# Kernel optimization log

Measured on AMD Instinct MI355X. Metric: run time of the kernel, lower is better.

## Reference

```python
"""Hybrid bidirectional encoder block (1 layer) with adaLN conditioning.

Per layer (pre-RMSNorm, adaLN shift/scale/gate from the per-sequence vector c):
  1. half-step SwiGLU FFN (macaron, residual weight 1/2)
  2. parallel head-group token mixing: ONE combined input projection whose columns
     are partitioned between
       A) short gated convolution group: y = B * conv3(C * x_in), centred depthwise conv
       B) bidirectional RWKV-7 time mixing group: forward + backward generalized
          delta-rule scans with data-dependent vector decay and in-context learning rate,
          separate decay / learning-rate parameters per direction, summed,
     outputs concatenated over head groups into ONE output projection
  3. half-step SwiGLU FFN (macaron, residual weight 1/2)
then a final adaLN-modulated RMSNorm.

Inputs: x (BATCH, SEQ, D_MODEL) float32, c (BATCH, D_MODEL) float32, plus weights.
Output: (BATCH, SEQ, D_MODEL).
"""
import jax, jax.numpy as jnp
from jax import lax

D_MODEL = 1024
BATCH = 4
SEQ = 8192
DEPTH = 1

D_MIX = D_MODEL
D_CONV = D_MIX // 2
CONV_WIDTH = 3
D_RWKV = D_MIX - D_CONV
RWKV_HEAD = 64
RWKV_HEADS = D_RWKV // RWKV_HEAD
DECAY_LORA = 64
AAA_LORA = 64
GATE_LORA = 128
N_DIR = 2
D_FF = 2816
N_LAYER_MOD = 9
RMS_EPS = 1e-6
GN_EPS = 64e-5
L2_EPS = 1e-12
MACARON = 0.5
RWKV_COLS = 3 * D_RWKV + DECAY_LORA + AAA_LORA + GATE_LORA
W_IN_COLS = 3 * D_CONV + RWKV_COLS


def rmsnorm(x, g):
    xf = x.astype(jnp.float32)
    y = xf * lax.rsqrt(jnp.mean(xf * xf, axis=-1, keepdims=True) + RMS_EPS)
    return (y * g.astype(jnp.float32)).astype(x.dtype)


def modulate(x, g, shift, scale):
    return rmsnorm(x, g) * (1.0 + scale[:, None, :]) + shift[:, None, :]


def swiglu(h, w_gate, w_up, w_down):
    a = jnp.einsum('btd,df->btf', h, w_gate)
    b = jnp.einsum('btd,df->btf', h, w_up)
    return jnp.einsum('btf,fd->btd', jax.nn.silu(a) * b, w_down)


def short_conv(u, conv_w, conv_b):
    C = u.shape[-1]
    rhs = conv_w.reshape(CONV_WIDTH, 1, C)
    pad = (CONV_WIDTH - 1) // 2
    y = lax.conv_general_dilated(u, rhs, window_strides=(1,), padding=((pad, pad),),
                                 dimension_numbers=('NWC', 'WIO', 'NWC'),
                                 feature_group_count=C)
    return y + conv_b


def centred_token_shift(u, mu):
    prev = jnp.pad(u, ((0, 0), (1, 0), (0, 0)))[:, :-1]
    nxt = jnp.pad(u, ((0, 0), (0, 1), (0, 0)))[:, 1:]
    return u + mu * (0.5 * (prev + nxt) - u)


def _heads(t):
    return t.reshape(t.shape[:-1] + (RWKV_HEADS, RWKV_HEAD))


def _dir_shared(t):
    s = jnp.stack([t, jnp.flip(t, axis=1)], axis=0)
    return jnp.moveaxis(s, 2, 0)


def _dir_own(t):
    s = jnp.stack([t[0], jnp.flip(t[1], axis=1)], axis=0)
    return jnp.moveaxis(s, 2, 0)


def _rwkv7_step(S, inp):
    r_t, w_t, k_t, v_t, kk_t, kka_t = inp
    sa = jnp.einsum('dbhvk,dbhk->dbhv', S, kk_t)
    S = (S * w_t[..., None, :] - sa[..., None] * kka_t[..., None, :]
         + v_t[..., None] * k_t[..., None, :])
    y = jnp.einsum('dbhvk,dbhk->dbhv', S, r_t)
    return S, y


def rwkv7_bidir(u, mu, w0, w_up, a0, a_up, g_up, k_k, k_a, r_k, gn_w, gn_b):
    f32 = jnp.float32
    Bsz, T, _ = u.shape
    u = centred_token_shift(u, mu)
    s1, s2, s3 = D_RWKV, 2 * D_RWKV, 3 * D_RWKV
    s4, s5 = s3 + DECAY_LORA, s3 + DECAY_LORA + AAA_LORA
    r, k, v, xw, xa, xg = jnp.split(u, [s1, s2, s3, s4, s5], axis=-1)
    r, k, v = r.astype(f32), k.astype(f32), v.astype(f32)
    z = w0.astype(f32)[:, None, None, :] + jnp.einsum(
        'btl,dlc->dbtc', jnp.tanh(xw), w_up).astype(f32)
    w = jnp.exp(-jnp.exp(-jax.nn.softplus(-z) - 0.5))
    a = jax.nn.sigmoid(a0.astype(f32)[:, None, None, :] + jnp.einsum(
        'btl,dlc->dbtc', xa, a_up).astype(f32))
    g = jnp.einsum('btl,lc->btc', jax.nn.sigmoid(xg), g_up).astype(f32)
    kk = _heads(k * k_k.astype(f32))
    kk = kk * lax.rsqrt(jnp.sum(kk * kk, axis=-1, keepdims=True) + L2_EPS)
    k_d = k[None] * (1.0 + (a - 1.0) * k_a.astype(f32))
    a_h, k_dh = _heads(a), _heads(k_d)
    r_h, v_h = _heads(r), _heads(v)
    xs = (_dir_shared(r_h), _dir_own(_heads(w)), _dir_own(k_dh), _dir_shared(v_h),
          _dir_shared(kk), _dir_own(kk[None] * a_h))
    S0 = jnp.zeros((N_DIR, Bsz, RWKV_HEADS, RWKV_HEAD, RWKV_HEAD), f32)
    _, ys = lax.scan(_rwkv7_step, S0, xs)
    ys = jnp.moveaxis(ys, 0, 2)
    y = ys[0] + jnp.flip(ys[1], axis=1)
    mean = jnp.mean(y, axis=-1, keepdims=True)
    var = jnp.mean(jnp.square(y - mean), axis=-1, keepdims=True)
    y = ((y - mean) * lax.rsqrt(var + GN_EPS)).reshape(Bsz, T, D_RWKV)
    y = y * gn_w.astype(f32) + gn_b.astype(f32)
    bonus = jnp.sum(r_h[None] * k_dh * _heads(r_k.astype(f32)), axis=(0, -1))[..., None] * v_h
    y = (y + bonus.reshape(Bsz, T, D_RWKV)) * g
    return y.astype(u.dtype)


def setup_inputs(seed: int = 0) -> dict:
    key = jax.random.key(seed)
    ks = iter(jax.random.split(key, 40))
    nrm = lambda shape, s: jax.random.normal(next(ks), shape, jnp.float32) * s
    L, D, F = DEPTH, D_MODEL, D_FF
    gain = lambda shape: 1.0 + nrm(shape, 0.02)
    return {
        "x": nrm((BATCH, SEQ, D), 1.0),
        "c": nrm((BATCH, D), 1.0),
        "ada_w": nrm((L, D, N_LAYER_MOD * D), 0.5 * D ** -0.5),
        "ada_b": nrm((L, N_LAYER_MOD * D), 0.02),
        "ffn1_norm": gain((L, D)),
        "ffn1_w_gate": nrm((L, D, F), D ** -0.5),
        "ffn1_w_up": nrm((L, D, F), D ** -0.5),
        "ffn1_w_down": nrm((L, F, D), F ** -0.5),
        "mix_norm": gain((L, D)),
        "w_in": nrm((L, D, W_IN_COLS), D ** -0.5),
        "conv_w": nrm((L, CONV_WIDTH, D_CONV), CONV_WIDTH ** -0.5),
        "conv_b": nrm((L, D_CONV), 0.02),
        "rwkv_mu": jax.random.uniform(next(ks), (L, RWKV_COLS), jnp.float32),
        "rwkv_w0": jax.random.uniform(next(ks), (L, N_DIR, D_RWKV), jnp.float32, -6.0, 1.0),
        "rwkv_w_up": nrm((L, N_DIR, DECAY_LORA, D_RWKV), 0.1 * DECAY_LORA ** -0.5),
        "rwkv_a0": nrm((L, N_DIR, D_RWKV), 0.1),
        "rwkv_a_up": nrm((L, N_DIR, AAA_LORA, D_RWKV), 0.1 * AAA_LORA ** -0.5),
        "rwkv_g_up": nrm((L, GATE_LORA, D_RWKV), GATE_LORA ** -0.5),
        "rwkv_k_k": 0.85 + nrm((L, D_RWKV), 0.02),
        "rwkv_k_a": 1.0 + nrm((L, D_RWKV), 0.02),
        "rwkv_r_k": nrm((L, D_RWKV), 0.1),
        "rwkv_gn_w": gain((L, D_RWKV)),
        "rwkv_gn_b": nrm((L, D_RWKV), 0.02),
        "w_out": nrm((L, D_MIX, D), D_MIX ** -0.5),
        "ffn2_norm": gain((L, D)),
        "ffn2_w_gate": nrm((L, D, F), D ** -0.5),
        "ffn2_w_up": nrm((L, D, F), D ** -0.5),
        "ffn2_w_down": nrm((L, F, D), F ** -0.5),
        "final_ada_w": nrm((D, 2 * D), 0.5 * D ** -0.5),
        "final_ada_b": nrm((2 * D,), 0.02),
        "final_norm": gain((D,)),
    }


def reference(x, c, ada_w, ada_b, ffn1_norm, ffn1_w_gate, ffn1_w_up, ffn1_w_down,
              mix_norm, w_in, conv_w, conv_b, rwkv_mu, rwkv_w0, rwkv_w_up, rwkv_a0,
              rwkv_a_up, rwkv_g_up, rwkv_k_k, rwkv_k_a, rwkv_r_k, rwkv_gn_w, rwkv_gn_b,
              w_out, ffn2_norm, ffn2_w_gate, ffn2_w_up, ffn2_w_down,
              final_ada_w, final_ada_b, final_norm):
    c_act = jax.nn.silu(c)
    for l in range(DEPTH):
        mod = jnp.einsum('bd,dm->bm', c_act, ada_w[l]) + ada_b[l]
        sh1, sc1, gt1, sh2, sc2, gt2, sh3, sc3, gt3 = jnp.split(mod, N_LAYER_MOD, axis=-1)
        h = modulate(x, ffn1_norm[l], sh1, sc1)
        x = x + MACARON * gt1[:, None, :] * swiglu(h, ffn1_w_gate[l], ffn1_w_up[l], ffn1_w_down[l])
        h = modulate(x, mix_norm[l], sh2, sc2)
        proj = jnp.einsum('btd,dk->btk', h, w_in[l])
        cb, cc, cx, ru = jnp.split(proj, [D_CONV, 2 * D_CONV, 3 * D_CONV], axis=-1)
        y_conv = cb * short_conv(cc * cx, conv_w[l], conv_b[l])
        y_rwkv = rwkv7_bidir(ru, rwkv_mu[l], rwkv_w0[l], rwkv_w_up[l], rwkv_a0[l],
                             rwkv_a_up[l], rwkv_g_up[l], rwkv_k_k[l], rwkv_k_a[l],
                             rwkv_r_k[l], rwkv_gn_w[l], rwkv_gn_b[l])
        y = jnp.einsum('btk,kd->btd', jnp.concatenate([y_conv, y_rwkv], axis=-1), w_out[l])
        x = x + gt2[:, None, :] * y
        h = modulate(x, ffn2_norm[l], sh3, sc3)
        x = x + MACARON * gt3[:, None, :] * swiglu(h, ffn2_w_gate[l], ffn2_w_up[l], ffn2_w_down[l])
    fmod = jnp.einsum('bd,dm->bm', c_act, final_ada_w) + final_ada_b
    fsh, fsc = jnp.split(fmod, 2, axis=-1)
    return modulate(x, final_norm, fsh, fsc)
```

## Files before the change

### kernel.hip

```cpp
#include <hip/hip_runtime.h>
#include <hip/hip_cooperative_groups.h>
#include <cstdio>
namespace cg = cooperative_groups;
namespace pg8 {
#define PG8_LAS __attribute__((address_space(3)))
typedef unsigned short bf16_t;
typedef short bf16x8 __attribute__((ext_vector_type(8)));
typedef float f32x4 __attribute__((ext_vector_type(4)));
typedef unsigned u32x4 __attribute__((ext_vector_type(4)));
constexpr int BM = 256, BK = 64, HALF = 128, HTB = HALF * BK * 2  , STAGE_BYTES = 8 * HTB, NXCD = 8, WGM = 8;

__host__ __device__ __forceinline__ int lds_byte(int r, int c) { const int st = (r >> 4) * 2 + (c >> 5), rr = r & 15, cc = c & 31, ob = rr * 64 + cc * 2; return st * 1024 + (ob ^ (((ob >> 9) & 1) << 5)); }
__host__ __device__ __forceinline__ void stage_rc(int b, int& R, int& C) { const int st = b / 1024, sb = b % 1024, swz = sb ^ (((sb >> 9) & 1) << 5); R = (st >> 1) * 16 + swz / 64; C = (st & 1) * 32 + (swz % 64) / 2; }
__host__ __device__ __forceinline__ int perm32(int rho) { const int n = rho >> 4, i = rho & 15; return 8 * (i >> 2) + 4 * n + (i & 3); }

struct Unit { int pm, pn; };
struct Gemm { const bf16_t* A; const bf16_t* Bt; int M, N, K; };

struct StaticOrder {
    int nM, nN, nwg, G, c;
    __host__ __device__ void init(int M, int N, int G_, int c_) { nM = M / BM; nN = N / BM; nwg = nM * nN; G = G_; c = c_; }
    __host__ __device__ bool next(int i, Unit& u) const {
        const long L = (long)i * G + c; if (L >= nwg) return false;
        int wgid = (int)L; { const int q = nwg / NXCD, r = nwg % NXCD, xcd = wgid % NXCD, off = wgid / NXCD; wgid = (xcd < r ? xcd * (q + 1) : r * (q + 1) + (xcd - r) * q) + off; }
// ... 246 lines not shown
                    }
        }
    }
};
}

__device__ __forceinline__ float wave_sum64(float v) {
#pragma unroll
    for (int o = 32; o >= 1; o >>= 1) v += __shfl_xor(v, o);
    return v;
}
__device__ __forceinline__ float sum8(float v) { v += __shfl_xor(v, 1); v += __shfl_xor(v, 2); v += __shfl_xor(v, 4); return v; }

__device__ __forceinline__ void p0_prologue(const Params& p, LAS unsigned char* lds, const int tid) {
    unsigned char* ws = p.ws;
    LAS float* sc = (LAS float*)lds;
    LAS float* red = (LAS float*)(lds + 16384);
    {
        const float* c = p.in[1];
        for (int i = tid; i < 4096; i += NTHREADS) { const float v = c[i]; sc[i] = v * sigm(v); }
    }
    __syncthreads();
    for (int cb = blockIdx.x; cb < 176; cb += gridDim.x) {
        const int cc = tid & 63, dg = tid >> 6, col = cb * 64 + cc;
        const float* W; const float* bias; float* dst; int ld, jc;
        if (col < 9216) { W = p.in[2]; bias = p.in[3]; dst = (float*)(ws + WS_MOD); ld = 9216; jc = col; }
        else { W = p.in[28]; bias = p.in[29]; dst = (float*)(ws + WS_FMOD); ld = 2048; jc = col - 9216; }
        float a0 = 0.f, a1 = 0.f, a2 = 0.f, a3 = 0.f;
        const float* wp = W + (size_t)(dg * 128) * ld + jc;
#pragma unroll 8
        for (int d = 0; d < 128; ++d) {
            const float w = wp[(size_t)d * ld]; const int dd = dg * 128 + d;
            a0 += sc[dd] * w; a1 += sc[1024 + dd] * w; a2 += sc[2048 + dd] * w; a3 += sc[3072 + dd] * w;
        }
        red[(dg * 64 + cc) * 4 + 0] = a0; red[(dg * 64 + cc) * 4 + 1] = a1; red[(dg * 64 + cc) * 4 + 2] = a2; red[(dg * 64 + cc) * 4 + 3] = a3;
        __syncthreads();
        if (tid < 256) {
            const int b = tid >> 6, c2 = tid & 63;
            float s = 0.f;
#pragma unroll
            for (int g = 0; g < 8; ++g) s += red[(g * 64 + c2) * 4 + b];
            const int col2 = cb * 64 + c2; const int jc2 = col2 < 9216 ? col2 : col2 - 9216;
            dst[(size_t)b * ld + jc2] = s + bias[jc2];
        }
        __syncthreads();
    }
    LAS float* tile = (LAS float*)(lds + 32768);
    for (int ti = blockIdx.x; ti < 5312; ti += gridDim.x) {
        int job, r;
        if (ti < 4224) { job = ti / 704; r = ti % 704; } else if (ti < 5056) { job = 6; r = ti - 4224; } else { job = 7; r = ti - 5056; }
        const float* W; int K, N;
        switch (job) {
            case 0: W = p.in[5]; K = 1024; N = 2816; break;
            case 1: W = p.in[6]; K = 1024; N = 2816; break;
            case 2: W = p.in[7]; K = 2816; N = 1024; break;
            case 3: W = p.in[25]; K = 1024; N = 2816; break;
            case 4: W = p.in[26]; K = 1024; N = 2816; break;
            case 5: W = p.in[27]; K = 2816; N = 1024; break;
            case 6: W = p.in[9]; K = 1024; N = 3328; break;
            default: W = p.in[23]; K = 1024; N = 1024; break;
        }
        const int nkt = K / 64, kt = r % nkt, ntile = r / nkt;
        {
            const int c = tid & 63, r0 = tid >> 6;
#pragma unroll
            for (int i = 0; i < 8; ++i) { const int kr = i * 8 + r0; tile[kr * 65 + c] = W[(size_t)(kt * 64 + kr) * N + ntile * 64 + c]; }
        }
        __syncthreads();
        {
            const int nl = tid >> 3, k8 = (tid & 7) * 8, n = ntile * 64 + nl;
            bf16_t* dst; int row;
            switch (job) {
                case 0: dst = (bf16_t*)(ws + WS_WGU1); row = 256 * (n >> 7) + (n & 127); break;
                case 1: dst = (bf16_t*)(ws + WS_WGU1); row = 256 * (n >> 7) + 128 + (n & 127); break;
                case 2: dst = (bf16_t*)(ws + WS_WD1); row = n; break;
                case 3: dst = (bf16_t*)(ws + WS_WGU2); row = 256 * (n >> 7) + (n & 127); break;
                case 4: dst = (bf16_t*)(ws + WS_WGU2); row = 256 * (n >> 7) + 128 + (n & 127); break;
                case 5: dst = (bf16_t*)(ws + WS_WD2); row = n; break;
                case 6: if (n < 1536) { dst = (bf16_t*)(ws + WS_WINC); row = n; } else { dst = (bf16_t*)(ws + WS_WINR); row = n - 1536; } break;
                default: dst = (bf16_t*)(ws + WS_WOUT); row = n; break;
            }
            float f[8];
#pragma unroll
            for (int q = 0; q < 8; ++q) f[q] = tile[(k8 + q) * 65 + nl];
            *(u32x4*)(dst + (size_t)row * K + kt * 64 + k8) = pack8_bf(f);
        }
        __syncthreads();
    }
    {
        bf16_t* WL = (bf16_t*)(ws + WS_WLORA);
        const float* w_up = p.in[14]; const float* a_up = p.in[16]; const float* g_up = p.in[17];
        for (int idx = blockIdx.x * NTHREADS + tid; idx < 2560 * 256; idx += gridDim.x * NTHREADS) {
            const int n = idx % 2560, k = idx / 2560;
            float val = 0.f;
            if (n < 1024) { const int d = n >> 9, c = n & 511; if (k < 64) val = w_up[(size_t)(d * 64 + k) * 512 + c]; }
            else if (n < 2048) { const int n2 = n - 1024, d = n2 >> 9, c = n2 & 511; if (k >= 64 && k < 128) val = a_up[(size_t)(d * 64 + k - 64) * 512 + c]; }
            else { const int c = n - 2048; if (k >= 128) val = g_up[(size_t)(k - 128) * 512 + c]; }
            WL[(size_t)n * 256 + k] = (bf16_t)(pk_bf16(val, val) & 0xffffu);
        }
    }
}

template <bool FINAL>
__device__ __forceinline__ void modulate_phase(const float* X, const float* gvec, const float* shift, const float* scale, int mod_ld, bf16_t* outH, float* outF, const int tid,
                                               const bf16_t* delta = nullptr, const float* dgate = nullptr) {
    const int lane = tid & 63, wid = tid >> 6;
    const int gw = blockIdx.x * 8 + wid, nw = gridDim.x * 8;
    f32x4 g4[4];
#pragma unroll
    for (int i = 0; i < 4; ++i) g4[i] = *(const f32x4*)(gvec + i * 256 + lane * 4);
    f32x4 x4[4], xn[4];
    if (gw < M_) {
#pragma unroll
        for (int i = 0; i < 4; ++i) x4[i] = *(const f32x4*)(X + (size_t)gw * 1024 + i * 256 + lane * 4);
    }
    for (int row = gw; row < M_; row += nw) {
        const int b = row >> 13;
        f32x4 sc4[4], sh4[4], gt[4]; u32x2 dw[4];
#pragma unroll
        for (int i = 0; i < 4; ++i) {
            sc4[i] = *(const f32x4*)(scale + (size_t)b * mod_ld + i * 256 + lane * 4);
            sh4[i] = *(const f32x4*)(shift + (size_t)b * mod_ld + i * 256 + lane * 4);
            if (FINAL) { dw[i] = *(const u32x2*)(delta + (size_t)row * 1024 + i * 256 + lane * 4); gt[i] = *(const f32x4*)(dgate + (size_t)b * 9216 + i * 256 + lane * 4); }
        }
        const int nrow = row + nw;
        if (nrow < M_) {
#pragma unroll
            for (int i = 0; i < 4; ++i) xn[i] = *(const f32x4*)(X + (size_t)nrow * 1024 + i * 256 + lane * 4);
        }
        float ss = 0.f;
#pragma unroll
        for (int i = 0; i < 4; ++i) {
            if (FINAL) x4[i] += (gt[i] * 0.5f) * (f32x4){bf_lo(dw[i].x), bf_hi(dw[i].x), bf_lo(dw[i].y), bf_hi(dw[i].y)};
            ss += x4[i][0] * x4[i][0] + x4[i][1] * x4[i][1] + x4[i][2] * x4[i][2] + x4[i][3] * x4[i][3];
        }
        ss = wave_sum64(ss);
        const float rstd = __builtin_amdgcn_rsqf(ss * (1.0f / 1024.0f) + 1e-6f);
#pragma unroll
        for (int i = 0; i < 4; ++i) {
            const f32x4 y = (x4[i] * rstd) * g4[i] * (sc4[i] + 1.0f) + sh4[i];
            if (FINAL) *(f32x4*)(outF + (size_t)row * 1024 + i * 256 + lane * 4) = y;
            else { u32x2 w; w.x = pk_bf16(y[0], y[1]); w.y = pk_bf16(y[2], y[3]); *(u32x2*)(outH + (size_t)row * 1024 + i * 256 + lane * 4) = w; }
        }
#pragma unroll
        for (int i = 0; i < 4; ++i) x4[i] = xn[i];
    }
}

__device__ __forceinline__ void prep_phase(const Params& p, const int tid) {
    const int lane = tid & 63, wid = tid >> 6;
    const int gw = blockIdx.x * 8 + wid, nw = gridDim.x * 8;
    unsigned char* ws = p.ws;
    const int c0 = lane * 8;
    const u32x4 z4 = {0u, 0u, 0u, 0u};
    {
        const bf16_t* PC = (const bf16_t*)(ws + WS_PROJC);
        bf16_t* YM = (bf16_t*)(ws + WS_YMIX);
        float cw0[8], cw1[8], cw2[8], cbv[8];
#pragma unroll
        for (int q = 0; q < 8; ++q) { cw0[q] = p.in[10][c0 + q]; cw1[q] = p.in[10][512 + c0 + q]; cw2[q] = p.in[10][1024 + c0 + q]; cbv[q] = p.in[11][c0 + q]; }
        for (int task = gw; task < M_ / 16; task += nw) {
            const int t0 = task * 16, tl0 = t0 & (T_ - 1);
            float up[8], uc[8], un[8], a[8], b[8];
            u32x4 n1c, n1x, n2c, n2x, cb1, cb2;
            if (tl0 == 0) {
#pragma unroll
                for (int q = 0; q < 8; ++q) up[q] = 0.f;
            } else {
                load8_bf(PC + (size_t)(t0 - 1) * 1536 + 512 + c0, a); load8_bf(PC + (size_t)(t0 - 1) * 1536 + 1024 + c0, b);
#pragma unroll
                for (int q = 0; q < 8; ++q) up[q] = a[q] * b[q];
            }
            load8_bf(PC + (size_t)t0 * 1536 + 512 + c0, a); load8_bf(PC + (size_t)t0 * 1536 + 1024 + c0, b);
#pragma unroll
            for (int q = 0; q < 8; ++q) uc[q] = a[q] * b[q];
            cb1 = *(const u32x4*)(PC + (size_t)t0 * 1536 + c0);
            if (tl0 + 1 < T_) { n1c = *(const u32x4*)(PC + (size_t)(t0 + 1) * 1536 + 512 + c0); n1x = *(const u32x4*)(PC + (size_t)(t0 + 1) * 1536 + 1024 + c0); } else { n1c = z4; n1x = z4; }
            for (int i = 0; i < 16; ++i) {
                const int tok = t0 + i;
                if (tl0 + i + 2 < T_ && i < 15) { n2c = *(const u32x4*)(PC + (size_t)(tok + 2) * 1536 + 512 + c0); n2x = *(const u32x4*)(PC + (size_t)(tok + 2) * 1536 + 1024 + c0); } else { n2c = z4; n2x = z4; }
                if (i < 15) cb2 = *(const u32x4*)(PC + (size_t)(tok + 1) * 1536 + c0); else cb2 = z4;
                unpack8_bf(n1c, a); unpack8_bf(n1x, b);
#pragma unroll
                for (int q = 0; q < 8; ++q) un[q] = a[q] * b[q];
                float cbr[8], y[8];
                unpack8_bf(cb1, cbr);
#pragma unroll
                for (int q = 0; q < 8; ++q) y[q] = cbr[q] * (cw0[q] * up[q] + cw1[q] * uc[q] + cw2[q] * un[q] + cbv[q]);
                *(u32x4*)(YM + (size_t)tok * 1024 + c0) = pack8_bf(y);
#pragma unroll
                for (int q = 0; q < 8; ++q) { up[q] = uc[q]; uc[q] = un[q]; }
                n1c = n2c; n1x = n2x; cb1 = cb2;
            }
        }
    }
    {
        const bf16_t* PR = (const bf16_t*)(ws + WS_PROJR);
        bf16_t* Ro = (bf16_t*)(ws + WS_R); bf16_t* Ko = (bf16_t*)(ws + WS_K); bf16_t* Vo = (bf16_t*)(ws + WS_V); bf16_t* KKo = (bf16_t*)(ws + WS_KK); bf16_t* APo = (bf16_t*)(ws + WS_AP);
        const float* mu = p.in[12]; const float* k_k = p.in[18];
        float mur[8], muk[8], muv[8], mus[4], kkw[8];
#pragma unroll
        for (int q = 0; q < 8; ++q) { mur[q] = mu[c0 + q]; muk[q] = mu[512 + c0 + q]; muv[q] = mu[1024 + c0 + q]; kkw[q] = k_k[c0 + q]; }
#pragma unroll
        for (int q = 0; q < 4; ++q) mus[q] = mu[1536 + lane * 4 + q];
#define PR_LOAD(R_, K_, V_, S_, tk) do { const bf16_t* b_ = PR + (size_t)(tk) * 1792; R_ = *(const u32x4*)(b_ + c0); K_ = *(const u32x4*)(b_ + 512 + c0); V_ = *(const u32x4*)(b_ + 1024 + c0); S_ = *(const u32x2*)(b_ + 1536 + lane * 4); } while (0)
#define PR_ZERO(R_, K_, V_, S_) do { R_ = z4; K_ = z4; V_ = z4; S_ = (u32x2){0u, 0u}; } while (0)
        for (int task = gw; task < M_ / 16; task += nw) {
            const int t0 = task * 16, tl0 = t0 & (T_ - 1);
            float pr[8], pk[8], pv[8], ps[4], cr[8], ck[8], cv[8], cs[4], nr[8], nk[8], nv[8], ns[4];
            u32x4 r1, k1, v1, r2, k2, v2; u32x2 s1, s2;
            {
                u32x4 r0, k0, v0; u32x2 s0;
                if (tl0 == 0) PR_ZERO(r0, k0, v0, s0); else PR_LOAD(r0, k0, v0, s0, t0 - 1);
                unpack8_bf(r0, pr); unpack8_bf(k0, pk); unpack8_bf(v0, pv); ps[0] = bf_lo(s0.x); ps[1] = bf_hi(s0.x); ps[2] = bf_lo(s0.y); ps[3] = bf_hi(s0.y);
                PR_LOAD(r0, k0, v0, s0, t0);
                unpack8_bf(r0, cr); unpack8_bf(k0, ck); unpack8_bf(v0, cv); cs[0] = bf_lo(s0.x); cs[1] = bf_hi(s0.x); cs[2] = bf_lo(s0.y); cs[3] = bf_hi(s0.y);
            }
            if (tl0 + 1 < T_) PR_LOAD(r1, k1, v1, s1, t0 + 1); else PR_ZERO(r1, k1, v1, s1);
            for (int i = 0; i < 16; ++i) {
                const int tok = t0 + i;
                if (tl0 + i + 2 < T_ && i < 15) PR_LOAD(r2, k2, v2, s2, tok + 2); else PR_ZERO(r2, k2, v2, s2);
                unpack8_bf(r1, nr); unpack8_bf(k1, nk); unpack8_bf(v1, nv); ns[0] = bf_lo(s1.x); ns[1] = bf_hi(s1.x); ns[2] = bf_lo(s1.y); ns[3] = bf_hi(s1.y);
                float rs[8], ks[8], vs[8], kkv[8], ss = 0.f;
#pragma unroll
                for (int q = 0; q < 8; ++q) {
                    rs[q] = cr[q] + mur[q] * (0.5f * (pr[q] + nr[q]) - cr[q]);
                    ks[q] = ck[q] + muk[q] * (0.5f * (pk[q] + nk[q]) - ck[q]);
                    vs[q] = cv[q] + muv[q] * (0.5f * (pv[q] + nv[q]) - cv[q]);
                    kkv[q] = ks[q] * kkw[q]; ss += kkv[q] * kkv[q];
                }
                ss = sum8(ss);
                const float rn = __builtin_amdgcn_rsqf(ss + 1e-12f);
#pragma unroll
                for (int q = 0; q < 8; ++q) kkv[q] *= rn;
                *(u32x4*)(Ro + (size_t)tok * 512 + c0) = pack8_bf(rs);
                *(u32x4*)(Ko + (size_t)tok * 512 + c0) = pack8_bf(ks);
                *(u32x4*)(Vo + (size_t)tok * 512 + c0) = pack8_bf(vs);
                *(u32x4*)(KKo + (size_t)tok * 512 + c0) = pack8_bf(kkv);
                float sv[4];
#pragma unroll
                for (int q = 0; q < 4; ++q) {
                    const float s = cs[q] + mus[q] * (0.5f * (ps[q] + ns[q]) - cs[q]);
                    const float th = 2.0f * sigm(2.0f * s) - 1.0f, sg = sigm(s);
                    sv[q] = lane < 16 ? th : (lane < 32 ? s : sg);
                }
                { u32x2 w; w.x = pk_bf16(sv[0], sv[1]); w.y = pk_bf16(sv[2], sv[3]); *(u32x2*)(APo + (size_t)tok * 256 + lane * 4) = w; }
#pragma unroll
                for (int q = 0; q < 8; ++q) { pr[q] = cr[q]; pk[q] = ck[q]; pv[q] = cv[q]; cr[q] = nr[q]; ck[q] = nk[q]; cv[q] = nv[q]; }
#pragma unroll
                for (int q = 0; q < 4; ++q) { ps[q] = cs[q]; cs[q] = ns[q]; }
                r1 = r2; k1 = k2; v1 = v2; s1 = s2;
            }
        }
#undef PR_LOAD
#undef PR_ZERO
    }
}

typedef float f32x2 __attribute__((ext_vector_type(2)));
template <int CTRL> __device__ __forceinline__ float dpp_add(float x) { return x + __int_as_float(__builtin_amdgcn_update_dpp(0, __float_as_int(x), CTRL, 0xf, 0xf, false)); }
__device__ __forceinline__ float allsum16(float x) { x = dpp_add<0x121>(x); x = dpp_add<0x122>(x); x = dpp_add<0x124>(x); x = dpp_add<0x128>(x); return x; }
#define SCAN_BAR() asm volatile("s_waitcnt lgkmcnt(0)\n\ts_barrier" ::: "memory")
constexpr int SC_STEP = 1024, SC_CH = 64, SC_BUF = SC_STEP * SC_CH, SC_NCH = T_ / SC_CH;
typedef _Float16 h8 __attribute__((ext_vector_type(8)));
struct ScanOps { f32x4 W; u32x4 KKWR, KKAKD; f32x4 VC; };
template <int S> __device__ __forceinline__ void scan_ld(ScanOps& o, const unsigned bp, const unsigned vp) {
    asm volatile("ds_read_b128 %0, %1 offset:%2" : "=v"(o.KKWR) : "v"(bp), "n"(S * SC_STEP + 256));
    asm volatile("ds_read_b128 %0, %1 offset:%2" : "=v"(o.VC) : "v"(vp), "n"(S * SC_STEP));
    asm volatile("ds_read_b128 %0, %1 offset:%2" : "=v"(o.W) : "v"(bp), "n"(S * SC_STEP));
    asm volatile("ds_read_b128 %0, %1 offset:%2" : "=v"(o.KKAKD) : "v"(bp), "n"(S * SC_STEP + 512));
}
template <int N> __device__ __forceinline__ void scan_wait(ScanOps& o) {
    asm volatile("s_waitcnt lgkmcnt(%4)" : "+v"(o.W), "+v"(o.KKWR), "+v"(o.KKAKD), "+v"(o.VC) : "n"(N));
}
__device__ __forceinline__ float scan_step(float (&st)[4], const ScanOps& o) {
    const h8 a = __builtin_bit_cast(h8, o.KKWR), b = __builtin_bit_cast(h8, o.KKAKD);
    const float v = o.VC[0];
    float pa = __builtin_fmaf(st[0], (float)a[0], o.VC[3]); pa = __builtin_fmaf(st[1], (float)a[1], pa); pa = __builtin_fmaf(st[2], (float)a[2], pa);
    float pb = __builtin_fmaf(st[0], (float)a[4], o.VC[1]); pb = __builtin_fmaf(st[1], (float)a[5], pb); pb = __builtin_fmaf(st[2], (float)a[6], pb);
    float sa = __builtin_fmaf(st[3], (float)a[3], pa);
    float pp = __builtin_fmaf(st[3], (float)a[7], pb);
    const float m0 = st[0] * o.W[0], m1 = st[1] * o.W[1];
    sa = dpp_add<0x121>(sa); pp = dpp_add<0x121>(pp);
    const float m2 = st[2] * o.W[2], m3 = st[3] * o.W[3];
    sa = dpp_add<0x122>(sa); pp = dpp_add<0x122>(pp);
    const float t0 = __builtin_fmaf((float)b[4], v, m0), t1 = __builtin_fmaf((float)b[5], v, m1);
    sa = dpp_add<0x124>(sa); pp = dpp_add<0x124>(pp);
    const float t2 = __builtin_fmaf((float)b[6], v, m2), t3 = __builtin_fmaf((float)b[7], v, m3);
    sa = dpp_add<0x128>(sa); pp = dpp_add<0x128>(pp);
    st[0] = __builtin_fmaf(-(float)b[0], sa, t0); st[1] = __builtin_fmaf(-(float)b[1], sa, t1); st[2] = __builtin_fmaf(-(float)b[2], sa, t2); st[3] = __builtin_fmaf(-(float)b[3], sa, t3);
    return __builtin_fmaf(-sa, o.VC[2], pp);
}
template <int S> __device__ __forceinline__ void scan_pair(float (&st)[4], float& ybuf, ScanOps& A, ScanOps& B, const unsigned bp, const unsigned vp, const int j,
                                                          bf16_t* const yrow, const long ystep) {
    scan_ld<S + 1>(B, bp, vp);
    scan_wait<4>(A);
    const float y0 = scan_step(st, A);
    ybuf = (j == (S & 15)) ? y0 : ybuf;
    if constexpr (S + 2 < SC_CH) { scan_ld<S + 2>(A, bp, vp); scan_wait<4>(B); } else { scan_wait<0>(B); }
    const float y1 = scan_step(st, B);
    ybuf = (j == ((S + 1) & 15)) ? y1 : ybuf;
    if constexpr (((S + 2) & 15) == 0) yrow[(long)((S + 2) / 16 - 1) * 16 * ystep] = (bf16_t)(pk_bf16(ybuf, ybuf) & 0xffffu);
    if constexpr (S + 2 < SC_CH) scan_pair<S + 2>(st, ybuf, A, B, bp, vp, j, yrow, ystep);
}

__device__ __forceinline__ void scan_phase(const Params& p, LAS unsigned char* lds, const int tid) {
    const int lane = tid & 63, wid = __builtin_amdgcn_readfirstlane(tid >> 6);
    unsigned char* ws = p.ws;
    const bf16_t* Rg = (const bf16_t*)(ws + WS_R); const bf16_t* Kg = (const bf16_t*)(ws + WS_K); const bf16_t* Vg = (const bf16_t*)(ws + WS_V); const bf16_t* KKg = (const bf16_t*)(ws + WS_KK);
    for (int unit = blockIdx.x; unit < 256; unit += gridDim.x) {
        const int xcd = unit & 7, jj = unit >> 3, seq = xcd * 8 + (jj >> 2), rg = jj & 3;
        const int dir = seq >> 5, b = (seq >> 3) & 3, h = seq & 7;
        const size_t tokbase = (size_t)b * T_; const int ch0 = h * 64;
        const bf16_t* DWg = (const bf16_t*)(ws + WS_OUT5 + (size_t)dir * SZ_TOK512);
        const bf16_t* AAg = (const bf16_t*)(ws + WS_OUT5 + (size_t)(2 + dir) * SZ_TOK512);
        bf16_t* YSg = (bf16_t*)(ws + (dir ? WS_YS1 : WS_YS0));
        if (wid >= 4) {
            const int pt = tid - 256, sl = pt >> 4, kq = pt & 15;
            float ka4[4];
#pragma unroll
            for (int q = 0; q < 4; ++q) ka4[q] = p.in[19][ch0 + 4 * kq + q];
            u32x2 rr[4], kr[4], kkr[4], ar[4], dr[4]; unsigned short vr[4];
#define SC_LOAD(c) do { _Pragma("unroll") for (int e = 0; e < 4; ++e) { const int s = (c) * SC_CH + sl + 16 * e; const int t = dir ? (T_ - 1 - s) : s; \
                const size_t o = (tokbase + t) * 512 + ch0 + 4 * kq; \
                rr[e] = *(const u32x2*)(Rg + o); kr[e] = *(const u32x2*)(Kg + o); kkr[e] = *(const u32x2*)(KKg + o); ar[e] = *(const u32x2*)(AAg + o); dr[e] = *(const u32x2*)(DWg + o); \
                vr[e] = Vg[(tokbase + t) * 512 + ch0 + rg * 16 + kq]; } } while (0)
#define SC_CONV(bufi) do { _Pragma("unroll") for (int e = 0; e < 4; ++e) { LAS unsigned char* bp = lds + (bufi) * SC_BUF + (sl + 16 * e) * SC_STEP; \
                const float r_[4] = {bf_lo(rr[e].x), bf_hi(rr[e].x), bf_lo(rr[e].y), bf_hi(rr[e].y)}; \
                const float k_[4] = {bf_lo(kr[e].x), bf_hi(kr[e].x), bf_lo(kr[e].y), bf_hi(kr[e].y)}; \
                const float q_[4] = {bf_lo(kkr[e].x), bf_hi(kkr[e].x), bf_lo(kkr[e].y), bf_hi(kkr[e].y)}; \
                const float a_[4] = {h_lo(ar[e].x), h_hi(ar[e].x), h_lo(ar[e].y), h_hi(ar[e].y)}; \
                const float d_[4] = {h_lo(dr[e].x), h_hi(dr[e].x), h_lo(dr[e].y), h_hi(dr[e].y)}; \
                f32x4 w4; float kka4[4], kd4[4], wr4[4]; float c1 = 0.f, c2 = 0.f; \
                _Pragma("unroll") for (int q = 0; q < 4; ++q) { w4[q] = __builtin_amdgcn_exp2f(-d_[q]); kka4[q] = q_[q] * a_[q]; kd4[q] = k_[q] * (1.0f + (a_[q] - 1.0f) * ka4[q]); wr4[q] = w4[q] * r_[q]; \
                    c1 += kka4[q] * r_[q]; c2 += kd4[q] * r_[q]; } \
                c1 = allsum16(c1); c2 = allsum16(c2); \
                const float vv = __uint_as_float((unsigned)vr[e] << 16); \
                u32x4 kkwr, kkakd; kkwr.x = pk_f16(q_[0], q_[1]); kkwr.y = pk_f16(q_[2], q_[3]); kkwr.z = pk_f16(wr4[0], wr4[1]); kkwr.w = pk_f16(wr4[2], wr4[3]); \
                kkakd.x = pk_f16(kka4[0], kka4[1]); kkakd.y = pk_f16(kka4[2], kka4[3]); kkakd.z = pk_f16(kd4[0], kd4[1]); kkakd.w = pk_f16(kd4[2], kd4[3]); \
                *(LAS f32x4*)(bp + 16 * kq) = w4; *(LAS u32x4*)(bp + 256 + 16 * kq) = kkwr; *(LAS u32x4*)(bp + 512 + 16 * kq) = kkakd; \
                *(LAS f32x4*)(bp + 768 + 16 * kq) = (f32x4){vv, vv * c2 * 0.0625f, c1, 0.f}; } } while (0)
            SC_LOAD(0); SC_CONV(0); SC_LOAD(1);
            SCAN_BAR();
            for (int c = 0; c < SC_NCH; ++c) {
                if (c + 1 < SC_NCH) { SC_CONV((c + 1) & 1); }
                if (c + 2 < SC_NCH) { SC_LOAD(c + 2); }
                SCAN_BAR();
            }
#undef SC_LOAD
#undef SC_CONV
        } else {
            const int j = lane & 15, rr_ = lane >> 4, row = rg * 16 + wid * 4 + rr_;
            float st[4] = {0.f, 0.f, 0.f, 0.f};
            float ybuf = 0.f;
            const unsigned lbase = (unsigned)(size_t)lds;
            const long ystep = dir ? -512 : 512;
            SCAN_BAR();
            for (int c = 0; c < SC_NCH; ++c) {
                const unsigned cb = lbase + (c & 1) * SC_BUF;
                const unsigned bp = cb + 16 * j, vp = cb + 768 + 16 * (wid * 4 + rr_);
                const int sg = c * SC_CH + j; const int t = dir ? (T_ - 1 - sg) : sg;
                bf16_t* const yrow = YSg + (tokbase + t) * 512 + ch0 + row;
                ScanOps A, B;
                scan_ld<0>(A, bp, vp);
                scan_pair<0>(st, ybuf, A, B, bp, vp, j, yrow, ystep);
                asm volatile("" : "+v"(st[0]), "+v"(st[1]), "+v"(st[2]), "+v"(st[3]));
                SCAN_BAR();
            }
        }
    }
}

__device__ __forceinline__ void combine_phase(const Params& p, const int tid) {
    const int lane = tid & 63, wid = tid >> 6;
    const int gw = blockIdx.x * 8 + wid, nw = gridDim.x * 8;
    unsigned char* ws = p.ws;
    const int c0 = lane * 8;
    const bf16_t* Y0 = (const bf16_t*)(ws + WS_YS0); const bf16_t* Y1 = (const bf16_t*)(ws + WS_YS1);
    const bf16_t* Rg = (const bf16_t*)(ws + WS_R); const bf16_t* Kg = (const bf16_t*)(ws + WS_K); const bf16_t* Vg = (const bf16_t*)(ws + WS_V);
    const bf16_t* A0 = (const bf16_t*)(ws + WS_OUT5 + 2 * SZ_TOK512); const bf16_t* A1 = (const bf16_t*)(ws + WS_OUT5 + 3 * SZ_TOK512); const bf16_t* Gg = (const bf16_t*)(ws + WS_OUT5 + 4 * SZ_TOK512);
    bf16_t* YM = (bf16_t*)(ws + WS_YMIX);
    float gnw[8], gnb[8], rk[8], ka[8];
#pragma unroll
    for (int q = 0; q < 8; ++q) { gnw[q] = p.in[21][c0 + q]; gnb[q] = p.in[22][c0 + q]; rk[q] = p.in[20][c0 + q]; ka[q] = p.in[19][c0 + q]; }
    u32x4 cur[8], nxt[8];
#define CMB_LOAD(dst, tk) do { const size_t o_ = (size_t)(tk) * 512 + c0; dst[0] = *(const u32x4*)(Y0 + o_); dst[1] = *(const u32x4*)(Y1 + o_); dst[2] = *(const u32x4*)(Rg + o_); dst[3] = *(const u32x4*)(Kg + o_); \
        dst[4] = *(const u32x4*)(Vg + o_); dst[5] = *(const u32x4*)(Gg + o_); dst[6] = *(const u32x4*)(A0 + o_); dst[7] = *(const u32x4*)(A1 + o_); } while (0)
    if (gw < M_) CMB_LOAD(cur, gw);
    for (int tok = gw; tok < M_; tok += nw) {
        if (tok + nw < M_) CMB_LOAD(nxt, tok + nw);
        float y0[8], y1[8], r[8], k[8], v[8], a0[8], a1[8], g[8];
        unpack8_bf(cur[0], y0); unpack8_bf(cur[1], y1); unpack8_bf(cur[2], r); unpack8_bf(cur[3], k); unpack8_bf(cur[4], v); unpack8_bf(cur[5], g);
        unpack8_h(cur[6], a0); unpack8_h(cur[7], a1);
        float y[8], s = 0.f, bs = 0.f;
#pragma unroll
        for (int q = 0; q < 8; ++q) { y[q] = y0[q] + y1[q]; s += y[q]; bs += r[q] * k[q] * rk[q] * (2.0f + (a0[q] + a1[q] - 2.0f) * ka[q]); }
        s = sum8(s); bs = sum8(bs);
        const float mean = s * (1.0f / 64.0f);
        float qv = 0.f;
#pragma unroll
        for (int q = 0; q < 8; ++q) { y[q] -= mean; qv += y[q] * y[q]; }
        qv = sum8(qv);
        const float rstd = __builtin_amdgcn_rsqf(qv * (1.0f / 64.0f) + 64e-5f);
        float o8[8];
#pragma unroll
        for (int q = 0; q < 8; ++q) o8[q] = ((y[q] * rstd) * gnw[q] + gnb[q] + bs * v[q]) * g[q];
        *(u32x4*)(YM + (size_t)tok * 1024 + 512 + c0) = pack8_bf(o8);
#pragma unroll
        for (int q = 0; q < 8; ++q) cur[q] = nxt[q];
    }
#undef CMB_LOAD
}

#define XB_TMO      128
#define XB_XCNT(j)  (256  + 64 * (j))
#define XB_XSUB(j)  (1280 + 64 * (j))
#define XB_XGEN(j)  (2304 + 64 * (j))
#define XB_TOP      3328
#define XB_TOPGEN   3392
#define XCD_BAR_WORDS 3456
#define XB_SPIN_CAP (1u << 18)

__device__ __forceinline__ unsigned xb_ld(unsigned* p)              { return __hip_atomic_load(p, __ATOMIC_RELAXED, __HIP_MEMORY_SCOPE_AGENT); }
__device__ __forceinline__ unsigned xb_add(unsigned* p, unsigned v) { return __hip_atomic_fetch_add(p, v, __ATOMIC_RELAXED, __HIP_MEMORY_SCOPE_AGENT); }
__device__ __forceinline__ unsigned xb_xcc_id() { return (unsigned)__builtin_amdgcn_s_getreg((3 << 11) | 20) & 0xFu; }
#define XB_SPIN(cond, bar) do { unsigned _sp = 0; while (cond) { __builtin_amdgcn_s_sleep(1); \
    if ((++_sp & 255u) == 0u) { if (xb_ld(&(bar)[XB_TMO])) break; if (_sp > XB_SPIN_CAP) { atomicAdd(&(bar)[XB_TMO], 1u); break; } } } } while (0)

struct XcdBarrier {
    unsigned* bar; unsigned x;
    volatile LAS unsigned* st;
};

__device__ __forceinline__ XcdBarrier xcd_barrier_post(unsigned* bar, volatile LAS unsigned* st) {
    XcdBarrier b; b.bar = bar; b.x = xb_xcc_id(); b.st = st;
    if (threadIdx.x == 0) (void)xb_add(&bar[XB_XCNT(b.x)], 1u);
    return b;
}
__device__ __forceinline__ void xcd_barrier_complete(unsigned* bar, unsigned x, unsigned& nloc, unsigned& nx) {
    const unsigned G = gridDim.x * gridDim.y * gridDim.z;
    unsigned sum, cnt, mine, sp = 0u;
    for (;;) {
        sum = 0u; cnt = 0u; mine = 0u;
#pragma unroll
        for (unsigned j = 0; j < 16; ++j) { const unsigned c = xb_ld(&bar[XB_XCNT(j)]); sum += c; cnt += (c > 0u) ? 1u : 0u; mine = (j == x) ? c : mine; }
        if (sum == G) break;
        __builtin_amdgcn_s_sleep(1);
        if ((++sp & 255u) == 0u) { if (xb_ld(&bar[XB_TMO])) break; if (sp > XB_SPIN_CAP) { atomicAdd(&bar[XB_TMO], 1u); break; } }
    }
    nloc = mine > 0u ? mine : 1u; nx = cnt > 0u ? cnt : 1u;
}

__device__ __forceinline__ void xcd_barrier(const XcdBarrier& b) {
    asm volatile("s_waitcnt vmcnt(0)" ::: "memory");
    __syncthreads();
    if (threadIdx.x == 0) {
        unsigned* bar = b.bar;
        __builtin_amdgcn_s_waitcnt(0);
        unsigned nloc = b.st[0], nx = b.st[1];
        if (nloc == 0u) { xcd_barrier_complete(bar, b.x, nloc, nx); b.st[0] = nloc; b.st[1] = nx; }
        const unsigned old = xb_add(&bar[XB_XSUB(b.x)], 1u);
        const unsigned gen = old / nloc;
        if (old + 1u == (gen + 1u) * nloc) {
            __builtin_amdgcn_fence(__ATOMIC_RELEASE, "agent");
            asm volatile("s_waitcnt vmcnt(0)" ::: "memory");
            const unsigned og = xb_add(&bar[XB_TOP], 1u);
            const unsigned tg = og / nx;
            if (og + 1u == (tg + 1u) * nx) xb_add(&bar[XB_TOPGEN], 1u);
            else XB_SPIN(xb_ld(&bar[XB_TOPGEN]) == tg, bar);
            __builtin_amdgcn_fence(__ATOMIC_ACQUIRE, "agent");
            xb_add(&bar[XB_XGEN(b.x)], 1u);
            asm volatile("s_waitcnt vmcnt(0)" ::: "memory");
        } else {
            XB_SPIN(xb_ld(&bar[XB_XGEN(b.x)]) == gen, bar);
            __builtin_amdgcn_fence(__ATOMIC_ACQUIRE, "agent");
            asm volatile("s_waitcnt vmcnt(0)" ::: "memory");
        }
    }
    __syncthreads();
}

#ifndef PROBE_MASK
#define PROBE_MASK 0
#endif
__global__ void __launch_bounds__(NTHREADS, 2) fwd_kernel(Params p) {
    extern __shared__ __attribute__((aligned(16))) unsigned char lds_raw[];
    LAS unsigned char* lds = (LAS unsigned char*)lds_raw;
    unsigned char* ws = p.ws;
    float* mod = (float*)(ws + WS_MOD); float* fmod = (float*)(ws + WS_FMOD);
    bf16_t* H = (bf16_t*)(ws + WS_H);
    if (threadIdx.x < 4) ((LAS unsigned*)(lds + 131072))[threadIdx.x] = 0u;
    __syncthreads();
    XcdBarrier bar; bar.bar = (unsigned*)(ws + WS_BAR); bar.x = 0; bar.st = (volatile LAS unsigned*)(lds + 131072);
    if (p.coop) bar = xcd_barrier_post((unsigned*)(ws + WS_BAR), (volatile LAS unsigned*)(lds + 131072));
    for (int ph = p.ph_lo; ph < p.ph_hi; ++ph) {
        for (int rep = 0; rep < (((PROBE_MASK >> ph) & 1) ? 2 : 1); ++rep) {
        if (rep) __syncthreads();
        int tid = threadIdx.x; asm volatile("" : "+v"(tid));
        switch (ph) {
            case 0: p0_prologue(p, lds, tid); break;
            case 1: modulate_phase<false>(p.in[0], p.in[4], mod + 0, mod + 1024, 9216, H, nullptr, tid); break;
            case 4: modulate_phase<false>(p.out, p.in[8], mod + 3072, mod + 4096, 9216, H, nullptr, tid); break;
            case 12: modulate_phase<false>(p.out, p.in[24], mod + 6144, mod + 7168, 9216, H, nullptr, tid); break;
            case 15: modulate_phase<true>(p.out, p.in[30], fmod + 0, fmod + 1024, 2048, nullptr, p.out, tid, H, mod + 8192); break;
            case 7: prep_phase(p, tid); break;
            case 9: scan_phase(p, lds, tid); break;
            case 10: combine_phase(p, tid); break;
            default: {
                pg8::Gemm g; pg8::EpiGen E;
                E.mode = 0; E.O = nullptr; E.ldo = 0; E.base = nullptr; E.out = nullptr; E.gate = nullptr; E.gscale = 1.f; E.w0 = p.in[13]; E.a0 = p.in[15];
                g.M = M_;
                switch (ph) {
                    case 2: g.A = H; g.Bt = (const bf16_t*)(ws + WS_WGU1); g.N = 5632; g.K = 1024; E.mode = 1; E.O = (bf16_t*)(ws + WS_HID); E.ldo = 2816; break;
                    case 3: g.A = (const bf16_t*)(ws + WS_HID); g.Bt = (const bf16_t*)(ws + WS_WD1); g.N = 1024; g.K = 2816; E.mode = 2; E.base = p.in[0]; E.out = p.out; E.gate = mod + 2048; E.gscale = 0.5f; break;
                    case 5: g.A = H; g.Bt = (const bf16_t*)(ws + WS_WINC); g.N = 1536; g.K = 1024; E.mode = 0; E.O = (bf16_t*)(ws + WS_PROJC); E.ldo = 1536; break;
                    case 6: g.A = H; g.Bt = (const bf16_t*)(ws + WS_WINR); g.N = 1792; g.K = 1024; E.mode = 0; E.O = (bf16_t*)(ws + WS_PROJR); E.ldo = 1792; break;
                    case 8: g.A = (const bf16_t*)(ws + WS_AP); g.Bt = (const bf16_t*)(ws + WS_WLORA); g.N = 2560; g.K = 256; E.mode = 3; E.O = (bf16_t*)(ws + WS_OUT5); E.ldo = 512; break;
                    case 11: g.A = (const bf16_t*)(ws + WS_YMIX); g.Bt = (const bf16_t*)(ws + WS_WOUT); g.N = 1024; g.K = 1024; E.mode = 2; E.base = p.out; E.out = p.out; E.gate = mod + 5120; E.gscale = 1.0f; break;
// ... 53 lines not shown
```

Before: 2.465 ms.

## Defer scan output reductions with batched DPP transpose-reduce; simplify prep loads

In the RWKV scan inner step, the per-step 16-lane reduction of the output partial (pp) is removed. Each lane instead keeps 16 unreduced partials, and one DPP transpose-reduce tree runs every 16 steps so lane j ends up with the sum for step j. This is meant to cut the DPP add chain on the serial critical path of each step. The c1 term is pre-scaled by 1/16 to make up for summing a term that had already been reduced. The prep phase also drops its manual register double-buffer prefetch in favour of direct loads, which may lose some latency hiding but lowers register pressure.

```diff
diff --git a/kernel.hip b/kernel.hip
--- a/kernel.hip
+++ b/kernel.hip
@@ -422,7 +422,6 @@
     const int gw = blockIdx.x * 8 + wid, nw = gridDim.x * 8;
     unsigned char* ws = p.ws;
     const int c0 = lane * 8;
-    const u32x4 z4 = {0u, 0u, 0u, 0u};
     {
         const bf16_t* PC = (const bf16_t*)(ws + WS_PROJC);
         bf16_t* YM = (bf16_t*)(ws + WS_YMIX);
@@ -432,7 +431,6 @@
         for (int task = gw; task < M_ / 16; task += nw) {
             const int t0 = task * 16, tl0 = t0 & (T_ - 1);
             float up[8], uc[8], un[8], a[8], b[8];
-            u32x4 n1c, n1x, n2c, n2x, cb1, cb2;
             if (tl0 == 0) {
 #pragma unroll
                 for (int q = 0; q < 8; ++q) up[q] = 0.f;
@@ -444,23 +442,23 @@
             load8_bf(PC + (size_t)t0 * 1536 + 512 + c0, a); load8_bf(PC + (size_t)t0 * 1536 + 1024 + c0, b);
 #pragma unroll
             for (int q = 0; q < 8; ++q) uc[q] = a[q] * b[q];
-            cb1 = *(const u32x4*)(PC + (size_t)t0 * 1536 + c0);
-            if (tl0 + 1 < T_) { n1c = *(const u32x4*)(PC + (size_t)(t0 + 1) * 1536 + 512 + c0); n1x = *(const u32x4*)(PC + (size_t)(t0 + 1) * 1536 + 1024 + c0); } else { n1c = z4; n1x = z4; }
             for (int i = 0; i < 16; ++i) {
                 const int tok = t0 + i;
-                if (tl0 + i + 2 < T_ && i < 15) { n2c = *(const u32x4*)(PC + (size_t)(tok + 2) * 1536 + 512 + c0); n2x = *(const u32x4*)(PC + (size_t)(tok + 2) * 1536 + 1024 + c0); } else { n2c = z4; n2x = z4; }
-                if (i < 15) cb2 = *(const u32x4*)(PC + (size_t)(tok + 1) * 1536 + c0); else cb2 = z4;
-                unpack8_bf(n1c, a); unpack8_bf(n1x, b);
-#pragma unroll
-                for (int q = 0; q < 8; ++q) un[q] = a[q] * b[q];
+                if (tl0 + i + 1 < T_) {
+                    load8_bf(PC + (size_t)(tok + 1) * 1536 + 512 + c0, a); load8_bf(PC + (size_t)(tok + 1) * 1536 + 1024 + c0, b);
+#pragma unroll
+                    for (int q = 0; q < 8; ++q) un[q] = a[q] * b[q];
+                } else {
+#pragma unroll
+                    for (int q = 0; q < 8; ++q) un[q] = 0.f;
+                }
                 float cbr[8], y[8];
-                unpack8_bf(cb1, cbr);
+                load8_bf(PC + (size_t)tok * 1536 + c0, cbr);
 #pragma unroll
                 for (int q = 0; q < 8; ++q) y[q] = cbr[q] * (cw0[q] * up[q] + cw1[q] * uc[q] + cw2[q] * un[q] + cbv[q]);
                 *(u32x4*)(YM + (size_t)tok * 1024 + c0) = pack8_bf(y);
 #pragma unroll
                 for (int q = 0; q < 8; ++q) { up[q] = uc[q]; uc[q] = un[q]; }
-                n1c = n2c; n1x = n2x; cb1 = cb2;
             }
         }
     }
@@ -473,24 +471,36 @@
         for (int q = 0; q < 8; ++q) { mur[q] = mu[c0 + q]; muk[q] = mu[512 + c0 + q]; muv[q] = mu[1024 + c0 + q]; kkw[q] = k_k[c0 + q]; }
 #pragma unroll
         for (int q = 0; q < 4; ++q) mus[q] = mu[1536 + lane * 4 + q];
-#define PR_LOAD(R_, K_, V_, S_, tk) do { const bf16_t* b_ = PR + (size_t)(tk) * 1792; R_ = *(const u32x4*)(b_ + c0); K_ = *(const u32x4*)(b_ + 512 + c0); V_ = *(const u32x4*)(b_ + 1024 + c0); S_ = *(const u32x2*)(b_ + 1536 + lane * 4); } while (0)
-#define PR_ZERO(R_, K_, V_, S_) do { R_ = z4; K_ = z4; V_ = z4; S_ = (u32x2){0u, 0u}; } while (0)
         for (int task = gw; task < M_ / 16; task += nw) {
             const int t0 = task * 16, tl0 = t0 & (T_ - 1);
             float pr[8], pk[8], pv[8], ps[4], cr[8], ck[8], cv[8], cs[4], nr[8], nk[8], nv[8], ns[4];
-            u32x4 r1, k1, v1, r2, k2, v2; u32x2 s1, s2;
+            if (tl0 == 0) {
+#pragma unroll
+                for (int q = 0; q < 8; ++q) { pr[q] = 0.f; pk[q] = 0.f; pv[q] = 0.f; }
+#pragma unroll
+                for (int q = 0; q < 4; ++q) ps[q] = 0.f;
+            } else {
+                const bf16_t* b = PR + (size_t)(t0 - 1) * 1792;
+                load8_bf(b + c0, pr); load8_bf(b + 512 + c0, pk); load8_bf(b + 1024 + c0, pv);
+                const u32x2 w = *(const u32x2*)(b + 1536 + lane * 4); ps[0] = bf_lo(w.x); ps[1] = bf_hi(w.x); ps[2] = bf_lo(w.y); ps[3] = bf_hi(w.y);
+            }
             {
-                u32x4 r0, k0, v0; u32x2 s0;
-                if (tl0 == 0) PR_ZERO(r0, k0, v0, s0); else PR_LOAD(r0, k0, v0, s0, t0 - 1);
-                unpack8_bf(r0, pr); unpack8_bf(k0, pk); unpack8_bf(v0, pv); ps[0] = bf_lo(s0.x); ps[1] = bf_hi(s0.x); ps[2] = bf_lo(s0.y); ps[3] = bf_hi(s0.y);
-                PR_LOAD(r0, k0, v0, s0, t0);
-                unpack8_bf(r0, cr); unpack8_bf(k0, ck); unpack8_bf(v0, cv); cs[0] = bf_lo(s0.x); cs[1] = bf_hi(s0.x); cs[2] = bf_lo(s0.y); cs[3] = bf_hi(s0.y);
+                const bf16_t* b = PR + (size_t)t0 * 1792;
+                load8_bf(b + c0, cr); load8_bf(b + 512 + c0, ck); load8_bf(b + 1024 + c0, cv);
+                const u32x2 w = *(const u32x2*)(b + 1536 + lane * 4); cs[0] = bf_lo(w.x); cs[1] = bf_hi(w.x); cs[2] = bf_lo(w.y); cs[3] = bf_hi(w.y);
             }
-            if (tl0 + 1 < T_) PR_LOAD(r1, k1, v1, s1, t0 + 1); else PR_ZERO(r1, k1, v1, s1);
             for (int i = 0; i < 16; ++i) {
                 const int tok = t0 + i;
-                if (tl0 + i + 2 < T_ && i < 15) PR_LOAD(r2, k2, v2, s2, tok + 2); else PR_ZERO(r2, k2, v2, s2);
-                unpack8_bf(r1, nr); unpack8_bf(k1, nk); unpack8_bf(v1, nv); ns[0] = bf_lo(s1.x); ns[1] = bf_hi(s1.x); ns[2] = bf_lo(s1.y); ns[3] = bf_hi(s1.y);
+                if (tl0 + i + 1 < T_) {
+                    const bf16_t* b = PR + (size_t)(tok + 1) * 1792;
+                    load8_bf(b + c0, nr); load8_bf(b + 512 + c0, nk); load8_bf(b + 1024 + c0, nv);
+                    const u32x2 w = *(const u32x2*)(b + 1536 + lane * 4); ns[0] = bf_lo(w.x); ns[1] = bf_hi(w.x); ns[2] = bf_lo(w.y); ns[3] = bf_hi(w.y);
+                } else {
+#pragma unroll
+                    for (int q = 0; q < 8; ++q) { nr[q] = 0.f; nk[q] = 0.f; nv[q] = 0.f; }
+#pragma unroll
+                    for (int q = 0; q < 4; ++q) ns[q] = 0.f;
+                }
                 float rs[8], ks[8], vs[8], kkv[8], ss = 0.f;
 #pragma unroll
                 for (int q = 0; q < 8; ++q) {
@@ -519,11 +529,8 @@
                 for (int q = 0; q < 8; ++q) { pr[q] = cr[q]; pk[q] = ck[q]; pv[q] = cv[q]; cr[q] = nr[q]; ck[q] = nk[q]; cv[q] = nv[q]; }
 #pragma unroll
                 for (int q = 0; q < 4; ++q) { ps[q] = cs[q]; cs[q] = ns[q]; }
-                r1 = r2; k1 = k2; v1 = v2; s1 = s2;
             }
         }
-#undef PR_LOAD
-#undef PR_ZERO
     }
 }
 
@@ -549,29 +556,45 @@
     float pa = __builtin_fmaf(st[0], (float)a[0], o.VC[3]); pa = __builtin_fmaf(st[1], (float)a[1], pa); pa = __builtin_fmaf(st[2], (float)a[2], pa);
     float pb = __builtin_fmaf(st[0], (float)a[4], o.VC[1]); pb = __builtin_fmaf(st[1], (float)a[5], pb); pb = __builtin_fmaf(st[2], (float)a[6], pb);
     float sa = __builtin_fmaf(st[3], (float)a[3], pa);
-    float pp = __builtin_fmaf(st[3], (float)a[7], pb);
+    const float pp = __builtin_fmaf(st[3], (float)a[7], pb);
     const float m0 = st[0] * o.W[0], m1 = st[1] * o.W[1];
-    sa = dpp_add<0x121>(sa); pp = dpp_add<0x121>(pp);
+    sa = dpp_add<0x121>(sa);
     const float m2 = st[2] * o.W[2], m3 = st[3] * o.W[3];
-    sa = dpp_add<0x122>(sa); pp = dpp_add<0x122>(pp);
+    sa = dpp_add<0x122>(sa);
     const float t0 = __builtin_fmaf((float)b[4], v, m0), t1 = __builtin_fmaf((float)b[5], v, m1);
-    sa = dpp_add<0x124>(sa); pp = dpp_add<0x124>(pp);
+    sa = dpp_add<0x124>(sa);
     const float t2 = __builtin_fmaf((float)b[6], v, m2), t3 = __builtin_fmaf((float)b[7], v, m3);
-    sa = dpp_add<0x128>(sa); pp = dpp_add<0x128>(pp);
+    sa = dpp_add<0x128>(sa);
     st[0] = __builtin_fmaf(-(float)b[0], sa, t0); st[1] = __builtin_fmaf(-(float)b[1], sa, t1); st[2] = __builtin_fmaf(-(float)b[2], sa, t2); st[3] = __builtin_fmaf(-(float)b[3], sa, t3);
     return __builtin_fmaf(-sa, o.VC[2], pp);
 }
-template <int S> __device__ __forceinline__ void scan_pair(float (&st)[4], float& ybuf, ScanOps& A, ScanOps& B, const unsigned bp, const unsigned vp, const int j,
+template <int CTRL> __device__ __forceinline__ float dpp_mov(float x) { return __int_as_float(__builtin_amdgcn_update_dpp(0, __float_as_int(x), CTRL, 0xf, 0xf, false)); }
+__device__ __forceinline__ float transpose_reduce16(float (&p)[16], const int j) {
+#define TR_A(lo, hi) asm volatile("v_add_f32_dpp %0, %0, %0 row_ror:8 row_mask:0xf bank_mask:0xc\n\tv_add_f32_dpp %0, %1, %1 row_ror:8 row_mask:0xf bank_mask:0x3" : "+v"(hi) : "v"(lo))
+    TR_A(p[0], p[8]); TR_A(p[1], p[9]); TR_A(p[2], p[10]); TR_A(p[3], p[11]); TR_A(p[4], p[12]); TR_A(p[5], p[13]); TR_A(p[6], p[14]); TR_A(p[7], p[15]);
+#undef TR_A
+#define TR_B(lo, hi) asm volatile("v_add_f32_dpp %0, %0, %0 row_ror:4 row_mask:0xf bank_mask:0xa\n\tv_add_f32_dpp %0, %1, %1 row_ror:12 row_mask:0xf bank_mask:0x5" : "+v"(hi) : "v"(lo))
+    TR_B(p[8], p[12]); TR_B(p[9], p[13]); TR_B(p[10], p[14]); TR_B(p[11], p[15]);
+#undef TR_B
+    const bool b1 = (j & 2) != 0, b0 = (j & 1) != 0;
+    float q0, q1;
+    { const float keep = b1 ? p[14] : p[12], send = b1 ? p[12] : p[14]; q0 = keep + dpp_mov<0x4E>(send); }
+    { const float keep = b1 ? p[15] : p[13], send = b1 ? p[13] : p[15]; q1 = keep + dpp_mov<0x4E>(send); }
+    const float keep = b0 ? q1 : q0, send = b0 ? q0 : q1;
+    return keep + dpp_mov<0xB1>(send);
+}
+template <int S> __device__ __forceinline__ void scan_pair(float (&st)[4], float (&pacc)[16], ScanOps& A, ScanOps& B, const unsigned bp, const unsigned vp, const int j,
                                                           bf16_t* const yrow, const long ystep) {
     scan_ld<S + 1>(B, bp, vp);
     scan_wait<4>(A);
-    const float y0 = scan_step(st, A);
-    ybuf = (j == (S & 15)) ? y0 : ybuf;
+    pacc[S & 15] = scan_step(st, A);
     if constexpr (S + 2 < SC_CH) { scan_ld<S + 2>(A, bp, vp); scan_wait<4>(B); } else { scan_wait<0>(B); }
-    const float y1 = scan_step(st, B);
-    ybuf = (j == ((S + 1) & 15)) ? y1 : ybuf;
-    if constexpr (((S + 2) & 15) == 0) yrow[(long)((S + 2) / 16 - 1) * 16 * ystep] = (bf16_t)(pk_bf16(ybuf, ybuf) & 0xffffu);
-    if constexpr (S + 2 < SC_CH) scan_pair<S + 2>(st, ybuf, A, B, bp, vp, j, yrow, ystep);
+    pacc[(S + 1) & 15] = scan_step(st, B);
+    if constexpr (((S + 2) & 15) == 0) {
+        const float y = transpose_reduce16(pacc, j);
+        yrow[(long)((S + 2) / 16 - 1) * 16 * ystep] = (bf16_t)(pk_bf16(y, y) & 0xffffu);
+    }
+    if constexpr (S + 2 < SC_CH) scan_pair<S + 2>(st, pacc, A, B, bp, vp, j, yrow, ystep);
 }
 
 __device__ __forceinline__ void scan_phase(const Params& p, LAS unsigned char* lds, const int tid) {
@@ -609,7 +632,7 @@
                 u32x4 kkwr, kkakd; kkwr.x = pk_f16(q_[0], q_[1]); kkwr.y = pk_f16(q_[2], q_[3]); kkwr.z = pk_f16(wr4[0], wr4[1]); kkwr.w = pk_f16(wr4[2], wr4[3]); \
                 kkakd.x = pk_f16(kka4[0], kka4[1]); kkakd.y = pk_f16(kka4[2], kka4[3]); kkakd.z = pk_f16(kd4[0], kd4[1]); kkakd.w = pk_f16(kd4[2], kd4[3]); \
                 *(LAS f32x4*)(bp + 16 * kq) = w4; *(LAS u32x4*)(bp + 256 + 16 * kq) = kkwr; *(LAS u32x4*)(bp + 512 + 16 * kq) = kkakd; \
-                *(LAS f32x4*)(bp + 768 + 16 * kq) = (f32x4){vv, vv * c2 * 0.0625f, c1, 0.f}; } } while (0)
+                *(LAS f32x4*)(bp + 768 + 16 * kq) = (f32x4){vv, vv * c2 * 0.0625f, c1 * 0.0625f, 0.f}; } } while (0)
             SC_LOAD(0); SC_CONV(0); SC_LOAD(1);
             SCAN_BAR();
             for (int c = 0; c < SC_NCH; ++c) {
@@ -622,7 +645,7 @@
         } else {
             const int j = lane & 15, rr_ = lane >> 4, row = rg * 16 + wid * 4 + rr_;
             float st[4] = {0.f, 0.f, 0.f, 0.f};
-            float ybuf = 0.f;
+            float pacc[16];
             const unsigned lbase = (unsigned)(size_t)lds;
             const long ystep = dir ? -512 : 512;
             SCAN_BAR();
@@ -633,7 +656,7 @@
                 bf16_t* const yrow = YSg + (tokbase + t) * 512 + ch0 + row;
                 ScanOps A, B;
                 scan_ld<0>(A, bp, vp);
-                scan_pair<0>(st, ybuf, A, B, bp, vp, j, yrow, ystep);
+                scan_pair<0>(st, pacc, A, B, bp, vp, j, yrow, ystep);
                 asm volatile("" : "+v"(st[0]), "+v"(st[1]), "+v"(st[2]), "+v"(st[3]));
                 SCAN_BAR();
             }
```

Result: faster. 2.413 ms (-2.1%).
